# Optimization experiments

Hardware: AMD Instinct MI355X
Metric: run time of the kernel (lower is better)

The kernel has to match this reference:

```python
import jax, jax.numpy as jnp
from jax import lax
import numpy as np

D_MODEL = 1024
BATCH = 8
SEQ = 2048
DEPTH = 2
DEC_BATCH = 128
DEC_SEQ = 8

N_META = 16
N_MIXERS = 2
N_GDN_LAYERS = (DEPTH + 1) // 2
N_RWKV_LAYERS = DEPTH // 2
GDN_QK_HEADS = 8
GDN_V_HEADS = 16
GDN_HEAD_K = 128
GDN_HEAD_V = 128
GDN_KEY_DIM = GDN_QK_HEADS * GDN_HEAD_K
GDN_VALUE_DIM = GDN_V_HEADS * GDN_HEAD_V
GDN_CONV_DIM = 2 * GDN_KEY_DIM + GDN_VALUE_DIM
GDN_IN_DIM = GDN_CONV_DIM + GDN_VALUE_DIM + 2 * GDN_V_HEADS
CONV_W = 4
CHUNK = 64
RWKV_HEAD = 64
RWKV_HEADS = D_MODEL // RWKV_HEAD
DECAY_LORA = 64
A_LORA = 64
RMS_EPS = 1e-6
GN_EPS = 64e-5


def rmsnorm(x, w):
    xf = x.astype(jnp.float32)
    return xf * lax.rsqrt(jnp.mean(xf * xf, -1, keepdims=True) + RMS_EPS) * w.astype(jnp.float32)


def l2norm(x, eps=1e-6):
    return x * lax.rsqrt(jnp.sum(x * x, -1, keepdims=True) + eps)


def causal_conv(u, buf, w):
    T = u.shape[1]
    up = jnp.concatenate([buf.astype(u.dtype), u], 1)
    y = up[:, 0:T] * w[:, 0]
    for j in range(1, CONV_W):
        y = y + up[:, j:j + T] * w[:, j]
    return jax.nn.silu(y), up[:, up.shape[1] - (CONV_W - 1):]


def gdn_chunked(q, k, v, g, beta, S0, chunk):
    B, T, H, DK = q.shape
    DV = v.shape[-1]
    n = T // chunk

    def blocks(t):
        t = t.reshape((B, n, chunk) + t.shape[2:])
        return t.transpose((1, 0, 3, 2) + tuple(range(4, t.ndim)))

    q, k, v, g, beta = blocks(q), blocks(k), blocks(v), blocks(g), blocks(beta)
    gc = jnp.cumsum(g, axis=-1)
    causal = jnp.tril(jnp.ones((chunk, chunk), bool))
    strict = jnp.tril(jnp.ones((chunk, chunk), bool), -1)
    decay = jnp.exp(jnp.where(causal, gc[..., :, None] - gc[..., None, :], -jnp.inf))
    kb = k * beta[..., None]
    vb = v * beta[..., None]
    L = jnp.where(strict, jnp.einsum('nbhik,nbhjk->nbhij', kb, k) * decay, 0.0)
    A = L + jnp.eye(chunk, dtype=L.dtype)
    rhs = jnp.concatenate([vb, kb * jnp.exp(gc)[..., None]], -1)
    sol = lax.linalg.triangular_solve(A, rhs, left_side=True, lower=True, unit_diagonal=True)
    u, wk = sol[..., :DV], sol[..., DV:]
    attn = jnp.einsum('nbhik,nbhjk->nbhij', q, k) * decay
    g_last = gc[..., -1]
    k_dec = k * jnp.exp(g_last[..., None] - gc)[..., None]
    q_dec = q * jnp.exp(gc)[..., None]

    def step(S, inp):
        u_c, w_c, a_c, qd_c, kd_c, gl_c = inp
        v_new = u_c - jnp.einsum('bhck,bhkv->bhcv', w_c, S)
        o = jnp.einsum('bhck,bhkv->bhcv', qd_c, S) + jnp.einsum('bhij,bhjv->bhiv', a_c, v_new)
        S = S * jnp.exp(gl_c)[..., None, None] + jnp.einsum('bhck,bhcv->bhkv', kd_c, v_new)
        return S, o

    S, o = lax.scan(step, S0.astype(jnp.float32), (u, wk, attn, q_dec, k_dec, g_last))
    return o.transpose(1, 0, 3, 2, 4).reshape(B, T, H, DV), S


def gdn_mixer(xn, S0, conv_buf, w_in, conv_w, a_log, dt_bias, gn_w, w_out, segments):
    B, T, _ = xn.shape
    proj = xn @ w_in
    c1 = GDN_CONV_DIM
    c2 = c1 + GDN_VALUE_DIM
    c3 = c2 + GDN_V_HEADS
    qkv, z, b, a = proj[..., :c1], proj[..., c1:c2], proj[..., c2:c3], proj[..., c3:]
    qkv, new_buf = causal_conv(qkv, conv_buf, conv_w)
    rep = GDN_V_HEADS // GDN_QK_HEADS
    q = jnp.repeat(l2norm(qkv[..., :GDN_KEY_DIM].reshape(B, T, GDN_QK_HEADS, GDN_HEAD_K)), rep, axis=2) * (GDN_HEAD_K ** -0.5)
    k = jnp.repeat(l2norm(qkv[..., GDN_KEY_DIM:2 * GDN_KEY_DIM].reshape(B, T, GDN_QK_HEADS, GDN_HEAD_K)), rep, axis=2)
    v = qkv[..., 2 * GDN_KEY_DIM:].reshape(B, T, GDN_V_HEADS, GDN_HEAD_V)
    beta = jax.nn.sigmoid(b)
    g = -jnp.exp(a_log.astype(jnp.float32)) * jax.nn.softplus(a + dt_bias)
    S = S0
    outs = []
    start = 0
    for length, chunk in segments:
        o_seg, S = gdn_chunked(q[:, start:start + length], k[:, start:start + length], v[:, start:start + length],
                               g[:, start:start + length], beta[:, start:start + length], S, chunk)
        outs.append(o_seg)
        start += length
    o = jnp.concatenate(outs, 1)
    o = rmsnorm(o, gn_w) * jax.nn.silu(z.reshape(B, T, GDN_V_HEADS, GDN_HEAD_V))
    return o.reshape(B, T, GDN_VALUE_DIM) @ w_out, S, new_buf


def rwkv_mixer(xn, S0, shift_prev, mu, w_rkvz, w0, w1, w2, a0, a1, a2, k_k, k_a, r_k, lnx_w, lnx_b, w_o):
    B, T, D = xn.shape
    H, N = RWKV_HEADS, RWKV_HEAD
    xprev = jnp.concatenate([shift_prev[:, None].astype(jnp.float32), xn[:, :-1]], 1)
    xx = xprev - xn
    xs = xn[None] + xx[None] * mu[:, None, None, :]
    rkvz = jnp.einsum('sbtd,sde->sbte', xs[:4], w_rkvz)
    r, k, v, z = rkvz[0], rkvz[1], rkvz[2], rkvz[3]
    w = -jax.nn.softplus(-(w0 + jnp.tanh(xs[4] @ w1) @ w2)) - 0.5
    a = jax.nn.sigmoid(a0 + (xs[5] @ a1) @ a2)
    kk = l2norm((k * k_k).reshape(B, T, H, N))
    k = k * (1.0 + (a - 1.0) * k_a)
    decay = jnp.exp(-jnp.exp(w))
    hs = lambda t: t.reshape(B, T, H, N)
    r_h, k_h, v_h, a_h, d_h = hs(r), hs(k), hs(v), hs(a), hs(decay)
    b_h = kk * a_h
    tm = lambda t: t.transpose(1, 0, 2, 3)

    def step(S, inp):
        r_t, k_t, v_t, d_t, kk_t, b_t = inp
        S = (S * d_t[:, :, None, :]
             + jnp.einsum('bhvk,bhk->bhv', S, -kk_t)[..., None] * b_t[:, :, None, :]
             + v_t[..., None] * k_t[:, :, None, :])
        return S, jnp.einsum('bhvk,bhk->bhv', S, r_t)

    S, y = lax.scan(step, S0.astype(jnp.float32), (tm(r_h), tm(k_h), tm(v_h), tm(d_h), tm(kk), tm(b_h)))
    y = y.transpose(1, 0, 2, 3)
    mean = jnp.mean(y, -1, keepdims=True)
    var = jnp.mean(jnp.square(y - mean), -1, keepdims=True)
    y = (y - mean) * lax.rsqrt(var + GN_EPS) * lnx_w.reshape(H, N) + lnx_b.reshape(H, N)
    y = y + jnp.sum(r_h * k_h * r_k, -1, keepdims=True) * v_h
    y = y.reshape(B, T, D) * jax.nn.silu(z)
    return y @ w_o, S, xn[:, -1]


def trunk(x, gdn_S, gdn_conv, rwkv_S, rwkv_shift, norm_w, final_norm_w, gdn_p, rwkv_p, segments):
    new_gdn_S, new_gdn_conv, new_rwkv_S, new_rwkv_shift = [], [], [], []
    for i in range(DEPTH):
        xn = rmsnorm(x, norm_w[i])
        j = i // N_MIXERS
        if i % N_MIXERS == 0:
            out, S, buf = gdn_mixer(xn, gdn_S[j], gdn_conv[j], *[p[j] for p in gdn_p], segments)
            new_gdn_S.append(S)
            new_gdn_conv.append(buf)
        else:
            out, S, sh = rwkv_mixer(xn, rwkv_S[j], rwkv_shift[j], *[p[j] for p in rwkv_p])
            new_rwkv_S.append(S)
            new_rwkv_shift.append(sh)
        x = x + out.astype(x.dtype)
    y = rmsnorm(x, final_norm_w).astype(x.dtype)
    return y, jnp.stack(new_gdn_S), jnp.stack(new_gdn_conv), jnp.stack(new_rwkv_S), jnp.stack(new_rwkv_shift)


def setup_inputs(seed: int = 0) -> dict:
    key = jax.random.key(seed)
    ks = jax.random.split(key, 32)
    nrm = jax.random.normal
    uni = jax.random.uniform
    D = D_MODEL
    NA, NB = N_GDN_LAYERS, N_RWKV_LAYERS
    dt = jnp.exp(uni(ks[12], (NA, GDN_V_HEADS), minval=float(np.log(1e-3)), maxval=float(np.log(1e-1))))
    return {
        'x_prompt': nrm(ks[0], (BATCH, SEQ, D)),
        'x_sample': nrm(ks[1], (DEC_BATCH, DEC_SEQ, D)),
        'state_gdn': 0.05 * nrm(ks[2], (NA, DEC_BATCH, GDN_V_HEADS, GDN_HEAD_K, GDN_HEAD_V)),
        'state_gdn_conv': nrm(ks[3], (NA, DEC_BATCH, CONV_W - 1, GDN_CONV_DIM)),
        'state_rwkv': 0.1 * nrm(ks[4], (NB, DEC_BATCH, RWKV_HEADS, RWKV_HEAD, RWKV_HEAD)),
        'state_rwkv_shift': nrm(ks[5], (NB, DEC_BATCH, D)),
        'meta_tokens': nrm(ks[6], (N_META, D)),
        'norm_w': 1.0 + 0.01 * nrm(ks[7], (DEPTH, D)),
        'final_norm_w': 1.0 + 0.01 * nrm(ks[8], (D,)),
        'gdn_w_in': nrm(ks[9], (NA, D, GDN_IN_DIM)) * D ** -0.5,
        'gdn_conv_w': nrm(ks[10], (NA, GDN_CONV_DIM, CONV_W)) * CONV_W ** -0.5,
        'gdn_a_log': jnp.log(uni(ks[11], (NA, GDN_V_HEADS), minval=1.0, maxval=16.0)),
        'gdn_dt_bias': dt + jnp.log(-jnp.expm1(-dt)),
        'gdn_norm_w': 1.0 + 0.01 * nrm(ks[13], (NA, GDN_HEAD_V)),
        'gdn_w_out': nrm(ks[14], (NA, GDN_VALUE_DIM, D)) * GDN_VALUE_DIM ** -0.5,
        'rwkv_mu': uni(ks[15], (NB, 6, D)),
        'rwkv_w_rkvz': nrm(ks[16], (NB, 4, D, D)) * D ** -0.5,
        'rwkv_w0': uni(ks[17], (NB, D), minval=-6.0, maxval=-1.0),
        'rwkv_w1': 0.1 * nrm(ks[18], (NB, D, DECAY_LORA)) * D ** -0.5,
        'rwkv_w2': 0.1 * nrm(ks[19], (NB, DECAY_LORA, D)) * DECAY_LORA ** -0.5,
        'rwkv_a0': 0.1 * nrm(ks[20], (NB, D)),
        'rwkv_a1': nrm(ks[21], (NB, D, A_LORA)) * D ** -0.5,
        'rwkv_a2': 0.1 * nrm(ks[22], (NB, A_LORA, D)) * A_LORA ** -0.5,
        'rwkv_k_k': 0.85 + 0.05 * nrm(ks[23], (NB, D)),
        'rwkv_k_a': 1.0 + 0.05 * nrm(ks[24], (NB, D)),
        'rwkv_r_k': 0.1 * nrm(ks[25], (NB, RWKV_HEADS, RWKV_HEAD)),
        'rwkv_lnx_w': 1.0 + 0.01 * nrm(ks[26], (NB, D)),
        'rwkv_lnx_b': 0.01 * nrm(ks[27], (NB, D)),
        'rwkv_w_o': nrm(ks[28], (NB, D, D)) * D ** -0.5,
    }


def reference(x_prompt, x_sample, state_gdn, state_gdn_conv, state_rwkv, state_rwkv_shift,
              meta_tokens, norm_w, final_norm_w,
              gdn_w_in, gdn_conv_w, gdn_a_log, gdn_dt_bias, gdn_norm_w, gdn_w_out,
              rwkv_mu, rwkv_w_rkvz, rwkv_w0, rwkv_w1, rwkv_w2, rwkv_a0, rwkv_a1, rwkv_a2,
              rwkv_k_k, rwkv_k_a, rwkv_r_k, rwkv_lnx_w, rwkv_lnx_b, rwkv_w_o):
    gdn_p = (gdn_w_in, gdn_conv_w, gdn_a_log, gdn_dt_bias, gdn_norm_w, gdn_w_out)
    rwkv_p = (rwkv_mu, rwkv_w_rkvz, rwkv_w0, rwkv_w1, rwkv_w2, rwkv_a0, rwkv_a1, rwkv_a2,
              rwkv_k_k, rwkv_k_a, rwkv_r_k, rwkv_lnx_w, rwkv_lnx_b, rwkv_w_o)
    f32 = jnp.float32
    Bp, Tp, _ = x_prompt.shape
    meta = jnp.broadcast_to(meta_tokens.astype(x_prompt.dtype)[None], (Bp, N_META, D_MODEL))
    xp = jnp.concatenate([meta, x_prompt], 1)
    z_gdn = jnp.zeros((N_GDN_LAYERS, Bp, GDN_V_HEADS, GDN_HEAD_K, GDN_HEAD_V), f32)
    z_conv = jnp.zeros((N_GDN_LAYERS, Bp, CONV_W - 1, GDN_CONV_DIM), f32)
    z_rwkv = jnp.zeros((N_RWKV_LAYERS, Bp, RWKV_HEADS, RWKV_HEAD, RWKV_HEAD), f32)
    z_shift = jnp.zeros((N_RWKV_LAYERS, Bp, D_MODEL), f32)
    y_p, p_gdn, p_gdn_conv, p_rwkv, p_rwkv_shift = trunk(
# ... rest of the reference not shown
```

## Files before the change

### kernel.hip

```cpp
#include <hip/hip_runtime.h>
#include <hip/hip_cooperative_groups.h>
#include <cstdio>
#include <cstring>
namespace cg = cooperative_groups;

#ifndef MK_COOP
#define MK_COOP 1
#endif

typedef _Float16 h16;
typedef _Float16 h16x8 __attribute__((ext_vector_type(8)));
typedef _Float16 h16x4 __attribute__((ext_vector_type(4)));
typedef _Float16 h16x2 __attribute__((ext_vector_type(2)));
typedef float f32x4 __attribute__((ext_vector_type(4)));
typedef float f32x2 __attribute__((ext_vector_type(2)));

namespace pg8 {
#define PG8_LAS __attribute__((address_space(3)))
constexpr int BM = 256, BK = 64, HALF = 128, HTB = HALF * BK * 2, STAGE_BYTES = 8 * HTB, NXCD = 8, WGM = 8;
__host__ __device__ __forceinline__ int lds_byte(int r, int c) { const int st = (r >> 4) * 2 + (c >> 5), rr = r & 15, cc = c & 31, ob = rr * 64 + cc * 2; return st * 1024 + (ob ^ (((ob >> 9) & 1) << 5)); }
__host__ __device__ __forceinline__ void stage_rc(int b, int& R, int& C) { const int st = b / 1024, sb = b % 1024, swz = sb ^ (((sb >> 9) & 1) << 5); R = (st >> 1) * 16 + swz / 64; C = (st & 1) * 32 + (swz % 64) / 2; }
__host__ __device__ __forceinline__ int perm32(int rho) { const int n = rho >> 4, i = rho & 15; return 8 * (i >> 2) + 4 * n + (i & 3); }
struct Unit { int pm, pn; };
struct Gemm { const h16* A; const h16* Bt; int M, N, K; };
// ... 311 lines not shown
            for (int ai = 0; ai < 2; ++ai)
#pragma unroll
                for (int m = 0; m < 4; ++m) { float* rowp = ba + (size_t)(row0 + ai * 128 + m * 16) * 32 + 8 * fq;
                    *(f32x4*)rowp = acc[ai][0][m][0]; *(f32x4*)(rowp + 4) = acc[ai][0][m][1]; }
        }
    }
};
struct EpiH16 {
    static constexpr bool PERM = true;
    h16* O; int ld;
    __device__ __forceinline__ void operator()(const f32x4 (&acc)[2][2][4][2], const pg8::Unit& u, int wr, int wc, int fr, int fq) const {
        const int row0 = u.pm * 256 + wr * 64 + fr, col0 = u.pn * 256 + wc * 32 + 8 * fq;
#pragma unroll
        for (int ai = 0; ai < 2; ++ai)
#pragma unroll
            for (int m = 0; m < 4; ++m) { h16* rowp = O + (size_t)(row0 + ai * 128 + m * 16) * ld + col0;
#pragma unroll
                for (int bj = 0; bj < 2; ++bj) *(h16x8*)(rowp + bj * 128) = pack8(acc[ai][bj][m][0], acc[ai][bj][m][1]); }
    }
};
struct EpiResX {
    static constexpr bool PERM = false;
    const float* meta; const float* xpr; const float* xsm; float* O;
    __device__ __forceinline__ void operator()(const f32x4 (&acc)[2][2][4][2], const pg8::Unit& u, int wr, int wc, int fr, int fq) const {
        const int row0 = u.pm * 256 + wr * 64 + fr, col0 = u.pn * 256 + wc * 32 + 4 * fq;
#pragma unroll
        for (int ai = 0; ai < 2; ++ai)
#pragma unroll
            for (int m = 0; m < 4; ++m) { const int row = row0 + ai * 128 + m * 16; if (row >= NR) continue;
                const float* xp;
                if (row < NPR) { const int b = row / TP, t = row - b * TP; xp = t < 16 ? meta + (size_t)t * DM : xpr + ((size_t)b * 2048 + (t - 16)) * DM; } else xp = xsm + (size_t)(row - NPR) * DM;
                xp += col0; float* rowp = O + (size_t)row * DM + col0;
#pragma unroll
                for (int bj = 0; bj < 2; ++bj)
#pragma unroll
                    for (int n = 0; n < 2; ++n) *(f32x4*)(rowp + bj * 128 + n * 16) = *(const f32x4*)(xp + bj * 128 + n * 16) + acc[ai][bj][m][n]; }
    }
};
struct EpiResB {
    static constexpr bool PERM = false;
    const float* base; float* O;
    __device__ __forceinline__ void operator()(const f32x4 (&acc)[2][2][4][2], const pg8::Unit& u, int wr, int wc, int fr, int fq) const {
        const int row0 = u.pm * 256 + wr * 64 + fr, col0 = u.pn * 256 + wc * 32 + 4 * fq;
#pragma unroll
        for (int ai = 0; ai < 2; ++ai)
#pragma unroll
            for (int m = 0; m < 4; ++m) { const int row = row0 + ai * 128 + m * 16; if (row >= NR) continue;
                const float* xp = base + (size_t)row * DM + col0; float* rowp = O + (size_t)row * DM + col0;
#pragma unroll
                for (int bj = 0; bj < 2; ++bj)
#pragma unroll
                    for (int n = 0; n < 2; ++n) *(f32x4*)(rowp + bj * 128 + n * 16) = *(const f32x4*)(xp + bj * 128 + n * 16) + acc[ai][bj][m][n]; }
    }
};
struct EpiG {
    static constexpr bool PERM = true;
    h16* rkvz; h16* lh;
    __device__ __forceinline__ void operator()(const f32x4 (&acc)[2][2][4][2], const pg8::Unit& u, int wr, int wc, int fr, int fq) const {
        const int s = u.pm / MT, i = u.pm - s * MT, row0 = i * 256 + wr * 64 + fr;
        if (s < 4) {
            h16* base = rkvz + (size_t)s * MP * 1024; const int col0 = (u.pn - 4 * s) * 256 + wc * 32 + 8 * fq;
#pragma unroll
            for (int ai = 0; ai < 2; ++ai)
#pragma unroll
                for (int m = 0; m < 4; ++m) { h16* rowp = base + (size_t)(row0 + ai * 128 + m * 16) * 1024 + col0;
#pragma unroll
                    for (int bj = 0; bj < 2; ++bj) *(h16x8*)(rowp + bj * 128) = pack8(acc[ai][bj][m][0], acc[ai][bj][m][1]); }
        } else if (wc < 2) {
            const int cb = (s == 4 ? 0 : 64) + wc * 32 + 8 * fq;
#pragma unroll
            for (int ai = 0; ai < 2; ++ai)
#pragma unroll
                for (int m = 0; m < 4; ++m) { h16* rowp = lh + (size_t)(row0 + ai * 128 + m * 16) * 256;
                    f32x4 v0 = acc[ai][0][m][0], v1 = acc[ai][0][m][1];
                    if (s == 4) {
#pragma unroll
                        for (int j = 0; j < 4; ++j) { v0[j] = tanhf(v0[j]); v1[j] = tanhf(v1[j]); } }
                    *(h16x8*)(rowp + cb) = pack8(v0, v1);
                    *(h16x8*)(rowp + 128 + cb) = pack8((f32x4){0.f, 0.f, 0.f, 0.f}, (f32x4){0.f, 0.f, 0.f, 0.f}); }
        }
    }
};
struct OrderG {
    pg8::StaticOrder so; int G, c;
    __device__ void init(int G_, int c_) { so.init(4 * MT * 256, 1024, G_, c_); G = G_; c = c_; }
    __device__ bool next(int i, pg8::Unit& u) const {
        long L = (long)i * G + c;
        if (L < 4 * MT * 4) { pg8::Unit v; so.next(i, v); u.pm = v.pm; u.pn = (v.pm / MT) * 4 + v.pn; return true; }
        L -= 4 * MT * 4; if (L >= 2 * MT) return false;
        const int s = 4 + (int)(L / MT), ii = (int)(L % MT); u.pm = s * MT + ii; u.pn = 12 + s; return true;
    }
};

__device__ __forceinline__ void phase_conv(const Args& a, float* ldsf) {
    const int tid = threadIdx.x, lane = tid & 63, wid = tid >> 6;
    const h16* pre = (const h16*)(a.ws + WS_QKVPRE); h16* qkv = (h16*)(a.ws + WS_QKV);
    const float* ba = (const float*)(a.ws + WS_BA); float* gb = (float*)(a.ws + WS_GB);
    const float* cst = a.in[I_SGC];
    for (int i = tid; i < 4096; i += NTHREADS) { const f32x4 w = *(const f32x4*)(a.in[I_CW] + (size_t)i * 4); ldsf[i] = w[0]; ldsf[4096 + i] = w[1]; ldsf[8192 + i] = w[2]; ldsf[12288 + i] = w[3]; }
    __syncthreads();
    for (int row = blockIdx.x * 8 + wid; row < NR; row += gridDim.x * 8) {
        int b, t; bool samp; row_bt(row, b, t, samp);
        for (int half = 0; half < 2; ++half) {
            h16x8 x[4][4];
#pragma unroll
            for (int sg = 0; sg < 4; ++sg) {
                const int c0 = (half * 4 + sg) * 512 + lane * 8;
#pragma unroll
                for (int jj = 0; jj < 4; ++jj) {
                    const int idx = t + jj;
                    if (idx >= 3) x[sg][jj] = *(const h16x8*)(pre + (size_t)(row - 3 + jj) * 4096 + c0);
                    else if (samp) { const float* bp = cst + ((size_t)b * 3 + idx) * 4096 + c0; const f32x4 p0 = *(const f32x4*)bp, p1 = *(const f32x4*)(bp + 4); x[sg][jj] = pack8(p0, p1); }
                    else x[sg][jj] = pack8((f32x4){0.f, 0.f, 0.f, 0.f}, (f32x4){0.f, 0.f, 0.f, 0.f});
                }
            }
#pragma unroll
            for (int sg = 0; sg < 4; ++sg) {
                const int seg = half * 4 + sg, c0 = seg * 512 + lane * 8;
                float y[8];
#pragma unroll
                for (int j = 0; j < 8; ++j) y[j] = 0.f;
#pragma unroll
                for (int jj = 0; jj < 4; ++jj) { const f32x4 w0 = *(const f32x4*)(ldsf + jj * 4096 + c0), w1 = *(const f32x4*)(ldsf + jj * 4096 + c0 + 4);
#pragma unroll
                    for (int j = 0; j < 4; ++j) { y[j] += (float)x[sg][jj][j] * w0[j]; y[4 + j] += (float)x[sg][jj][4 + j] * w1[j]; } }
                float ss = 0.f;
#pragma unroll
                for (int j = 0; j < 8; ++j) { y[j] = siluf_(y[j]); ss += y[j] * y[j]; }
                float sc = 1.0f;
                if (seg < 4) { ss = red16(ss); sc = rsqrtf(ss + 1e-6f) * (seg < 2 ? 0.08838834764831845f : 1.0f); }
                h16x8 o;
#pragma unroll
                for (int j = 0; j < 8; ++j) o[j] = (h16)(y[j] * sc);
                *(h16x8*)(qkv + (size_t)row * 4096 + c0) = o;
                float* cso = nullptr;
                if (!samp && t >= TP - 3) cso = a.out + O_PGC + ((size_t)b * 3 + (t - (TP - 3))) * 4096 + c0;
                if (samp && t >= 5) cso = a.out + O_SGC + ((size_t)b * 3 + (t - 5)) * 4096 + c0;
                if (cso) { const h16x8 u = x[sg][3]; *(f32x4*)cso = (f32x4){(float)u[0], (float)u[1], (float)u[2], (float)u[3]}; *(f32x4*)(cso + 4) = (f32x4){(float)u[4], (float)u[5], (float)u[6], (float)u[7]}; }
            }
        }
        if (lane < 16) {
            const float bv = ba[(size_t)row * 32 + lane], av = ba[(size_t)row * 32 + 16 + lane];
            gb[(size_t)row * 32 + lane] = sigmoidf_(bv);
            gb[(size_t)row * 32 + 16 + lane] = -expf(a.in[I_ALOG][lane]) * softplusf_(av + a.in[I_DTB][lane]);
        }
    }
}

__device__ __forceinline__ void phase_gdn_scan(const Args& a, float* ldsf) {
    const int tid = threadIdx.x;
    const int vl = tid >> 3, kq = tid & 7;
    const h16* qkv = (const h16*)(a.ws + WS_QKV); const float* gb = (const float*)(a.ws + WS_GB); h16* obuf = (h16*)(a.ws + WS_OBUF);
    const int stt = tid >> 6, sp = tid & 63;
    for (int it = 256 + blockIdx.x; it < 256 + 4096; it += gridDim.x) {
        const bool samp = it >= 256; const int q = samp ? it - 256 : it;
        const int seq = q >> 1, vhalf = q & 1, b = seq >> 4, hv = seq & 15, hq = hv >> 1;
        const int T = samp ? 8 : TP, row0 = samp ? NPR + b * 8 : b * TP;
        const int v = vhalf * 64 + vl;
        float S[16];
        if (samp) { const float* spp = a.in[I_SG] + ((size_t)(b * 16 + hv) * 128 + kq * 16) * 128 + v;
#pragma unroll
            for (int i = 0; i < 16; ++i) S[i] = spp[(size_t)i * 128]; }
        else {
#pragma unroll
            for (int i = 0; i < 16; ++i) S[i] = 0.f; }
        h16x4 pqk; h16 pv; float pg = 0.f, pb = 0.f;
        { const h16* rp = qkv + (size_t)(row0 + stt) * 4096;
          pqk = *(const h16x4*)(rp + (sp < 32 ? hq * 128 + sp * 4 : 1024 + hq * 128 + (sp - 32) * 4)); pv = rp[2048 + hv * 128 + vhalf * 64 + sp];
          if (tid < 8) { pb = gb[(size_t)(row0 + tid) * 32 + hv]; pg = gb[(size_t)(row0 + tid) * 32 + 16 + hv]; } }
        __syncthreads();
        int cur = 0;
        for (int t0 = 0; t0 < T; t0 += 8) {
            float* Lb = ldsf + cur * 2576;
            *(f32x4*)(Lb + (sp < 32 ? 0 : 1024) + stt * 128 + (sp & 31) * 4) = (f32x4){(float)pqk[0], (float)pqk[1], (float)pqk[2], (float)pqk[3]};
            Lb[2048 + stt * 64 + sp] = (float)pv;
            if (tid < 8) { Lb[2560 + tid] = fexp_(pg); Lb[2568 + tid] = pb; }
            __syncthreads();
            if (t0 + 8 < T) { const h16* rp = qkv + (size_t)(row0 + t0 + 8 + stt) * 4096;
                pqk = *(const h16x4*)(rp + (sp < 32 ? hq * 128 + sp * 4 : 1024 + hq * 128 + (sp - 32) * 4)); pv = rp[2048 + hv * 128 + vhalf * 64 + sp];
                if (tid < 8) { pb = gb[(size_t)(row0 + t0 + 8 + tid) * 32 + hv]; pg = gb[(size_t)(row0 + t0 + 8 + tid) * 32 + 16 + hv]; } }
#pragma unroll 2
            for (int tt = 0; tt < 8; ++tt) {
                const float al = Lb[2560 + tt], be = Lb[2568 + tt], vv = Lb[2048 + tt * 64 + vl];
                const f32x4* kp = (const f32x4*)(Lb + 1024 + tt * 128 + kq * 16); const f32x4* qp = (const f32x4*)(Lb + tt * 128 + kq * 16);
                float kr[16];
                float dot = 0.f;
#pragma unroll
                for (int i = 0; i < 4; ++i) { const f32x4 kv = kp[i]; kr[4 * i] = kv[0]; kr[4 * i + 1] = kv[1]; kr[4 * i + 2] = kv[2]; kr[4 * i + 3] = kv[3]; }
#pragma unroll
                for (int i = 0; i < 16; ++i) dot += kr[i] * S[i];
                dot = red8(dot);
                const float c = be * (vv - al * dot);
                float od = 0.f;
#pragma unroll
                for (int i = 0; i < 4; ++i) { const f32x4 qv = qp[i];
#pragma unroll
                    for (int j = 0; j < 4; ++j) { const float s = al * S[4 * i + j] + kr[4 * i + j] * c; S[4 * i + j] = s; od += qv[j] * s; } }
                od = red8(od);
                if (kq == 0) obuf[(size_t)(row0 + t0 + tt) * 2048 + hv * 128 + v] = (h16)od;
            }
            cur ^= 1;
        }
        float* so = a.out + (samp ? O_SG : O_PG) + ((size_t)(b * 16 + hv) * 128 + kq * 16) * 128 + v;
#pragma unroll
        for (int i = 0; i < 16; ++i) so[(size_t)i * 128] = S[i];
    }
}

__device__ __forceinline__ void phase_gdn_pre(const Args& a, float* ldsf) {
    const int tid = threadIdx.x, hb = tid >> 8, ht = tid & 255, hw = ht >> 6, l = tid & 63, lr = l & 15, lq = l >> 4;
    const h16* qkv = (const h16*)(a.ws + WS_QKV); const float* gb = (const float*)(a.ws + WS_GB);
    h16* UT = (h16*)(a.ws + WS_UT); h16* WW = (h16*)(a.ws + WS_WW); h16* AQ = (h16*)(a.ws + WS_AQ); float* GC = (float*)(a.ws + WS_GC);
    float* Am = ldsf + hb * 4352;
    float* gs = Am + 4096, *bs = Am + 4160, *gcs = Am + 4224;
    const int niter = (NITEM + gridDim.x * 2 - 1) / (gridDim.x * 2);
    for (int n = 0; n < niter; ++n) {
        const int itm = (n * gridDim.x + blockIdx.x) * 2 + hb;
        const bool valid = itm < NITEM;
        const int seq = valid ? itm / NCH : 0, c = valid ? itm - seq * NCH : 0, b = seq >> 4, hv = seq & 15, hq = hv >> 1;
        const int rowb = b * TP + 64 * c, nval = (TP - 64 * c) < 64 ? (TP - 64 * c) : 64;
        const int ib = hw;
        h16x8 aq[4], ak[4], kf[4][4]; h16x2 xr[32]; float gv = 0.f, bv = 0.f;
#pragma unroll
        for (int ks = 0; ks < 4; ++ks) { aq[ks] = *(const h16x8*)(qkv + (size_t)(rowb + 16 * ib + lr) * 4096 + hq * 128 + 32 * ks + 8 * lq); ak[ks] = *(const h16x8*)(qkv + (size_t)(rowb + 16 * ib + lr) * 4096 + 1024 + hq * 128 + 32 * ks + 8 * lq);
#pragma unroll
            for (int jb = 0; jb < 4; ++jb) kf[jb][ks] = *(const h16x8*)(qkv + (size_t)(rowb + 16 * jb + lr) * 4096 + 1024 + hq * 128 + 32 * ks + 8 * lq); }
        { const h16* xp = qkv + (size_t)rowb * 4096 + (ht < 128 ? 2048 + hv * 128 + ht : 1024 + hq * 128 + (ht - 128));
#pragma unroll
          for (int i = 0; i < 32; ++i) { xr[i][0] = xp[(size_t)(2 * i) * 4096]; xr[i][1] = xp[(size_t)(2 * i + 1) * 4096]; } }
        if (ht < 64 && ht < nval) { gv = gb[(size_t)(rowb + ht) * 32 + 16 + hv]; bv = gb[(size_t)(rowb + ht) * 32 + hv]; }
        __syncthreads();
        if (ht < 64) { gs[ht] = gv; bs[ht] = bv; }
        __syncthreads();
        if (ht < 64) { float sgc = 0.f;
#pragma unroll
            for (int j4 = 0; j4 < 16; ++j4) { const f32x4 g4 = *(const f32x4*)(gs + 4 * j4);
#pragma unroll
                for (int jj = 0; jj < 4; ++jj) sgc += (4 * j4 + jj <= ht) ? g4[jj] : 0.f; }
            gcs[ht] = sgc; if (valid) GC[(size_t)itm * 64 + ht] = sgc; }
        __syncthreads();
        if (valid) {
            float gci[4], bei[4];
#pragma unroll
            for (int r = 0; r < 4; ++r) { gci[r] = gcs[16 * ib + 4 * lq + r]; bei[r] = bs[16 * ib + 4 * lq + r]; }
#pragma unroll
            for (int jb = 0; jb < 4; ++jb) {
                h16* aqp = AQ + (size_t)itm * 4096 + (size_t)(16 * ib + 4 * lq) * 64 + 16 * jb + lr;
                if (jb > ib) {
#pragma unroll
                    for (int r = 0; r < 4; ++r) aqp[r * 64] = (h16)0.f;
                } else {
                    f32x4 ckk = (f32x4){0.f, 0.f, 0.f, 0.f}, cqk = (f32x4){0.f, 0.f, 0.f, 0.f};
#pragma unroll
                    for (int ks = 0; ks < 4; ++ks) {
                        ckk = __builtin_amdgcn_mfma_f32_16x16x32_f16(ak[ks], kf[jb][ks], ckk, 0, 0, 0); cqk = __builtin_amdgcn_mfma_f32_16x16x32_f16(aq[ks], kf[jb][ks], cqk, 0, 0, 0); }
                    const int j = 16 * jb + lr; const float gcj = gcs[j];
#pragma unroll
                    for (int r = 0; r < 4; ++r) { const int i = 16 * ib + 4 * lq + r; const float dec = fexp_(gci[r] - gcj);
                        Am[i * 64 + j] = (j < i) ? bei[r] * ckk[r] * dec : 0.f;
                        aqp[r * 64] = (h16)((j <= i) ? cqk[r] * dec : 0.f); }
                }
            }
        }
        __syncthreads();
        if (valid) {
            float x[64];
            if (ht < 128) {
#pragma unroll
                for (int i = 0; i < 64; ++i) x[i] = (float)xr[i >> 1][i & 1] * bs[i]; }
            else {
#pragma unroll
                for (int i = 0; i < 64; ++i) x[i] = (float)xr[i >> 1][i & 1] * bs[i] * fexp_(gcs[i]); }
            {
                f32x4 ab0[8], ab1[8];
#define SUB_LOAD(dst, i, c) do { _Pragma("unroll") for (int v_ = 0; v_ < 8; ++v_) if (32 * (c) + 4 * v_ < (i)) dst[v_] = *(const f32x4*)(Am + (i) * 64 + 32 * (c) + 4 * v_); } while (0)
#define SUB_FMA(src, i, c) do { _Pragma("unroll") for (int v_ = 0; v_ < 8; ++v_) { const int j_ = 32 * (c) + 4 * v_; \
                    if (j_ < (i))     a0 = __builtin_fmaf(src[v_][0], x[j_], a0); if (j_ + 1 < (i)) a1 = __builtin_fmaf(src[v_][1], x[j_ + 1], a1); \
                    if (j_ + 2 < (i)) a2 = __builtin_fmaf(src[v_][2], x[j_ + 2], a2); if (j_ + 3 < (i)) a3 = __builtin_fmaf(src[v_][3], x[j_ + 3], a3); } } while (0)
                SUB_LOAD(ab0, 1, 0);
#pragma unroll
                for (int i = 1; i < 33; i += 2) {
                    { float a0 = 0.f, a1 = 0.f, a2 = 0.f, a3 = 0.f; SUB_LOAD(ab1, i + 1, 0); __builtin_amdgcn_sched_barrier(0); SUB_FMA(ab0, i, 0); x[i] -= (a0 + a1) + (a2 + a3); }
                    { float a0 = 0.f, a1 = 0.f, a2 = 0.f, a3 = 0.f; SUB_LOAD(ab0, i + 2, 0); __builtin_amdgcn_sched_barrier(0); SUB_FMA(ab1, i + 1, 0); x[i + 1] -= (a0 + a1) + (a2 + a3); }
                }
#pragma unroll
                for (int i = 33; i < 64; ++i) {
                    float a0 = 0.f, a1 = 0.f, a2 = 0.f, a3 = 0.f;
                    SUB_LOAD(ab1, i, 1); __builtin_amdgcn_sched_barrier(0); SUB_FMA(ab0, i, 0);
                    if (i + 1 < 64) SUB_LOAD(ab0, i + 1, 0);
                    __builtin_amdgcn_sched_barrier(0); SUB_FMA(ab1, i, 1);
                    x[i] -= (a0 + a1) + (a2 + a3);
                }
#undef SUB_LOAD
#undef SUB_FMA
            }
            if (ht < 128) { h16* up = UT + (size_t)itm * 8192 + (size_t)ht * 64;
#pragma unroll
                for (int i8 = 0; i8 < 8; ++i8) { h16x8 o;
#pragma unroll
                    for (int jj = 0; jj < 8; ++jj) o[jj] = (h16)x[8 * i8 + jj];
                    *(h16x8*)(up + 8 * i8) = o; } }
            else { h16* wp = WW + (size_t)itm * 8192 + (ht - 128);
#pragma unroll
                for (int i = 0; i < 64; ++i) wp[(size_t)i * 128] = (h16)x[i]; }
        }
    }
}

__device__ __forceinline__ void phase_gdn_chunk_scan(const Args& a, unsigned char* smem) {
    const int tid = threadIdx.x, wid = tid >> 6, l = tid & 63, lr = l & 15, lq = l >> 4;
    const int ib = wid & 3, vp = wid >> 2;
    const h16* qkv = (const h16*)(a.ws + WS_QKV);
    const h16* UT = (const h16*)(a.ws + WS_UT); const h16* WW = (const h16*)(a.ws + WS_WW); const h16* AQ = (const h16*)(a.ws + WS_AQ); const float* GC = (const float*)(a.ws + WS_GC);
    h16* obuf = (h16*)(a.ws + WS_OBUF);
    h16* ST = (h16*)smem;
    h16* vnT = ST + 64 * 136;
    h16* vsT = vnT + 64 * 72;
    h16* kT = vsT + 64 * 72;
    for (int it = blockIdx.x; it < 256; it += gridDim.x) {
        const int seq = it >> 1, vhalf = it & 1, b = seq >> 4, hv = seq & 15, hq = hv >> 1, v0 = vhalf * 64;
        __syncthreads();
        for (int e = tid; e < 64 * 136 / 8; e += NTHREADS) *(h16x8*)(ST + e * 8) = pack8((f32x4){0.f, 0.f, 0.f, 0.f}, (f32x4){0.f, 0.f, 0.f, 0.f});
        f32x4 Sacc[4];
#pragma unroll
        for (int vt = 0; vt < 4; ++vt) Sacc[vt] = (f32x4){0.f, 0.f, 0.f, 0.f};
        h16x8 wf[4], qf[4], af[2], ks0, ks1; h16x4 ut[2]; f32x4 gcr; float gl;
        const int si = tid >> 3, skg = tid & 7;
#define GDN_LOAD(c) do { const int itm_ = seq * NCH + (c); const int rowb_ = b * TP + 64 * (c); \
            _Pragma("unroll") for (int ks = 0; ks < 4; ++ks) { wf[ks] = *(const h16x8*)(WW + (size_t)itm_ * 8192 + (size_t)(16 * ib + lr) * 128 + 32 * ks + 8 * lq); \
                qf[ks] = *(const h16x8*)(qkv + (size_t)(rowb_ + 16 * ib + lr) * 4096 + hq * 128 + 32 * ks + 8 * lq); } \
            _Pragma("unroll") for (int k2 = 0; k2 < 2; ++k2) af[k2] = *(const h16x8*)(AQ + (size_t)itm_ * 4096 + (size_t)(16 * ib + lr) * 64 + 32 * k2 + 8 * lq); \
            _Pragma("unroll") for (int vt = 0; vt < 2; ++vt) ut[vt] = *(const h16x4*)(UT + (size_t)itm_ * 8192 + (size_t)(v0 + 16 * (2 * vp + vt) + lr) * 64 + 16 * ib + 4 * lq); \
            gcr = *(const f32x4*)(GC + (size_t)itm_ * 64 + 16 * ib + 4 * lq); gl = GC[(size_t)itm_ * 64 + 63]; \
            { const h16* kp_ = qkv + (size_t)(rowb_ + si) * 4096 + 1024 + hq * 128 + 16 * skg; ks0 = *(const h16x8*)kp_; ks1 = *(const h16x8*)(kp_ + 8); } } while (0)
        GDN_LOAD(0);
        for (int c = 0; c < NCH; ++c) {
            const int rowb = b * TP + 64 * c, nval = (TP - 64 * c) < 64 ? (TP - 64 * c) : 64;
            __syncthreads();
#pragma unroll
            for (int jj = 0; jj < 8; ++jj) { kT[(16 * skg + jj) * 72 + si] = ks0[jj]; kT[(16 * skg + 8 + jj) * 72 + si] = ks1[jj]; }
            f32x4 c1[2], c2[2];
#pragma unroll
            for (int vt = 0; vt < 2; ++vt) { c1[vt] = (f32x4){0.f, 0.f, 0.f, 0.f}; c2[vt] = (f32x4){0.f, 0.f, 0.f, 0.f}; }
#pragma unroll
            for (int vt = 0; vt < 2; ++vt)
#pragma unroll
                for (int ks = 0; ks < 4; ++ks) { const h16x8 bf = *(const h16x8*)(ST + (16 * (2 * vp + vt) + lr) * 136 + 32 * ks + 8 * lq);
                    c1[vt] = __builtin_amdgcn_mfma_f32_16x16x32_f16(wf[ks], bf, c1[vt], 0, 0, 0); c2[vt] = __builtin_amdgcn_mfma_f32_16x16x32_f16(qf[ks], bf, c2[vt], 0, 0, 0); }
            const float egl = fexp_(gl);
            f32x4 eg, es;
#pragma unroll
            for (int r = 0; r < 4; ++r) { eg[r] = fexp_(gcr[r]); es[r] = fexp_(gl - gcr[r]); }
#pragma unroll
            for (int vt = 0; vt < 2; ++vt) { h16x4 vn, vs;
#pragma unroll
                for (int r = 0; r < 4; ++r) { const float x = (float)ut[vt][r] - c1[vt][r]; vn[r] = (h16)x; vs[r] = (h16)(x * es[r]); }
                *(h16x4*)(vnT + (16 * (2 * vp + vt) + lr) * 72 + 16 * ib + 4 * lq) = vn; *(h16x4*)(vsT + (16 * (2 * vp + vt) + lr) * 72 + 16 * ib + 4 * lq) = vs; }
            const h16x8 afc0 = af[0], afc1 = af[1];
            __syncthreads();
            if (c + 1 < NCH) GDN_LOAD(c + 1);
#pragma unroll
            for (int vt = 0; vt < 2; ++vt) {
                f32x4 c3 = (f32x4){0.f, 0.f, 0.f, 0.f};
                c3 = __builtin_amdgcn_mfma_f32_16x16x32_f16(afc0, *(const h16x8*)(vnT + (16 * (2 * vp + vt) + lr) * 72 + 8 * lq), c3, 0, 0, 0);
                c3 = __builtin_amdgcn_mfma_f32_16x16x32_f16(afc1, *(const h16x8*)(vnT + (16 * (2 * vp + vt) + lr) * 72 + 32 + 8 * lq), c3, 0, 0, 0);
#pragma unroll
                for (int r = 0; r < 4; ++r) { const int i = 16 * ib + 4 * lq + r;
                    if (i < nval) obuf[(size_t)(rowb + i) * 2048 + hv * 128 + v0 + 16 * (2 * vp + vt) + lr] = (h16)(eg[r] * c2[vt][r] + c3[r]); }
            }
            const h16x8 ka0 = *(const h16x8*)(kT + (16 * wid + lr) * 72 + 8 * lq), ka1 = *(const h16x8*)(kT + (16 * wid + lr) * 72 + 32 + 8 * lq);
#pragma unroll
            for (int vt = 0; vt < 4; ++vt) {
                Sacc[vt] = Sacc[vt] * egl;
                Sacc[vt] = __builtin_amdgcn_mfma_f32_16x16x32_f16(ka0, *(const h16x8*)(vsT + (16 * vt + lr) * 72 + 8 * lq), Sacc[vt], 0, 0, 0);
                Sacc[vt] = __builtin_amdgcn_mfma_f32_16x16x32_f16(ka1, *(const h16x8*)(vsT + (16 * vt + lr) * 72 + 32 + 8 * lq), Sacc[vt], 0, 0, 0);
                h16x4 sh;
#pragma unroll
                for (int r = 0; r < 4; ++r) sh[r] = (h16)Sacc[vt][r];
                *(h16x4*)(ST + (16 * vt + lr) * 136 + 16 * wid + 4 * lq) = sh;
            }
        }
#undef GDN_LOAD
        float* so = a.out + O_PG + ((size_t)(b * 16 + hv) * 128 + 16 * wid + 4 * lq) * 128 + v0 + lr;
#pragma unroll
        for (int vt = 0; vt < 4; ++vt)
#pragma unroll
            for (int r = 0; r < 4; ++r) so[(size_t)r * 128 + 16 * vt] = Sacc[vt][r];
    }
}

__device__ __forceinline__ void phase_gdn_gate(const Args& a) {
    const int lane = threadIdx.x & 63, wid = threadIdx.x >> 6;
    const h16* obuf = (const h16*)(a.ws + WS_OBUF); const h16* z = (const h16*)(a.ws + WS_Z); h16* og = (h16*)(a.ws + WS_OG);
    const f32x4 gw0 = *(const f32x4*)(a.in[I_GNW] + (lane & 15) * 8), gw1 = *(const f32x4*)(a.in[I_GNW] + (lane & 15) * 8 + 4);
    for (int row = blockIdx.x * 8 + wid; row < NR; row += gridDim.x * 8) {
        f32x4 o0[4], o1[4]; h16x8 zz[4], oh[4];
#pragma unroll
        for (int j = 0; j < 4; ++j) { const size_t e = (size_t)row * 2048 + j * 512 + lane * 8; oh[j] = *(const h16x8*)(obuf + e); zz[j] = *(const h16x8*)(z + e); }
#pragma unroll
        for (int j = 0; j < 4; ++j) { o0[j] = (f32x4){(float)oh[j][0], (float)oh[j][1], (float)oh[j][2], (float)oh[j][3]}; o1[j] = (f32x4){(float)oh[j][4], (float)oh[j][5], (float)oh[j][6], (float)oh[j][7]}; }
#pragma unroll
        for (int j = 0; j < 4; ++j) {
            const float ss = red16(sq4(o0[j]) + sq4(o1[j]));
            const float sc = rsqrtf(ss * (1.0f / 128.0f) + 1e-6f);
            h16x8 r;
#pragma unroll
            for (int i = 0; i < 4; ++i) { r[i] = (h16)(o0[j][i] * sc * gw0[i] * siluf_((float)zz[j][i])); r[4 + i] = (h16)(o1[j][i] * sc * gw1[i] * siluf_((float)zz[j][4 + i])); }
            *(h16x8*)(og + (size_t)row * 2048 + j * 512 + lane * 8) = r;
        }
    }
}

__device__ __forceinline__ void phase_shift(const Args& a) {
    const int lane = threadIdx.x & 63, wid = threadIdx.x >> 6;
    const float* x1 = (const float*)(a.ws + WS_X1); h16* xs = (h16*)(a.ws + WS_XS);
    const float* nw = a.in[I_NW] + DM; const float* mu = a.in[I_MU];
    for (int pr = blockIdx.x * 8 + wid; pr < NR / 2; pr += gridDim.x * 8) {
        const int row = pr * 2;
        int b, t; bool samp; row_bt(row, b, t, samp);
        f32x4 xa[4], xb[4], xp[4];
#pragma unroll
        for (int i = 0; i < 4; ++i) { xa[i] = *(const f32x4*)(x1 + (size_t)row * DM + i * 256 + lane * 4); xb[i] = *(const f32x4*)(x1 + (size_t)(row + 1) * DM + i * 256 + lane * 4); }
        if (t > 0) {
#pragma unroll
            for (int i = 0; i < 4; ++i) xp[i] = *(const f32x4*)(x1 + (size_t)(row - 1) * DM + i * 256 + lane * 4); }
        else if (samp) {
#pragma unroll
            for (int i = 0; i < 4; ++i) xp[i] = *(const f32x4*)(a.in[I_SRS] + (size_t)b * DM + i * 256 + lane * 4); }
        else {
#pragma unroll
            for (int i = 0; i < 4; ++i) xp[i] = (f32x4){0.f, 0.f, 0.f, 0.f}; }
        float sa = 0.f, sb = 0.f, sp = 0.f;
#pragma unroll
        for (int i = 0; i < 4; ++i) { sa += sq4(xa[i]); sb += sq4(xb[i]); sp += sq4(xp[i]); }
        sa = wsum(sa); sb = wsum(sb);
        const float ca = rsqrtf(sa * (1.0f / 1024.0f) + 1e-6f), cb = rsqrtf(sb * (1.0f / 1024.0f) + 1e-6f);
        float cp = 1.0f;
        if (t > 0) { sp = wsum(sp); cp = rsqrtf(sp * (1.0f / 1024.0f) + 1e-6f); }
#pragma unroll
        for (int i = 0; i < 4; ++i) { const f32x4 w = *(const f32x4*)(nw + i * 256 + lane * 4); xa[i] = xa[i] * ca * w; xb[i] = xb[i] * cb * w; if (t > 0) xp[i] = xp[i] * cp * w; }
        for (int s = 0; s < 6; ++s) {
#pragma unroll
            for (int i = 0; i < 4; ++i) { const f32x4 m = *(const f32x4*)(mu + (size_t)s * DM + i * 256 + lane * 4);
                const f32x4 r0 = xa[i] + (xp[i] - xa[i]) * m, r1 = xb[i] + (xa[i] - xb[i]) * m;
                h16x4 o0, o1; o0[0] = (h16)r0[0]; o0[1] = (h16)r0[1]; o0[2] = (h16)r0[2]; o0[3] = (h16)r0[3]; o1[0] = (h16)r1[0]; o1[1] = (h16)r1[1]; o1[2] = (h16)r1[2]; o1[3] = (h16)r1[3];
// ... 263 lines not shown
```

Measured before the change: 2.026 ms.

## Block the triangular solve with an MFMA off-diagonal update and specialise the decode scan

The forward-substitution triangular solve in the GDN pre-phase is split into two 32-row halves. The off-diagonal 32x32 block update now runs as fp16 MFMA through a new LDS staging area (XT), so only the two diagonal blocks stay scalar. Separately, the per-token scan loop handles only the 8-token sample sequences. It drops the prompt path and prefetches the next item's state and inputs while computing, and it writes one output per lane via a select instead of one predicated store per token. This raises LDS use per half-block and rounds the intermediate update to fp16, which costs precision.

```diff
diff --git a/kernel.hip b/kernel.hip
--- a/kernel.hip
+++ b/kernel.hip
@@ -487,66 +487,64 @@
     const int vl = tid >> 3, kq = tid & 7;
     const h16* qkv = (const h16*)(a.ws + WS_QKV); const float* gb = (const float*)(a.ws + WS_GB); h16* obuf = (h16*)(a.ws + WS_OBUF);
     const int stt = tid >> 6, sp = tid & 63;
-    for (int it = 256 + blockIdx.x; it < 256 + 4096; it += gridDim.x) {
-        const bool samp = it >= 256; const int q = samp ? it - 256 : it;
-        const int seq = q >> 1, vhalf = q & 1, b = seq >> 4, hv = seq & 15, hq = hv >> 1;
-        const int T = samp ? 8 : TP, row0 = samp ? NPR + b * 8 : b * TP;
-        const int v = vhalf * 64 + vl;
+    float Sn[16]; h16x4 pqk = {}; h16 pv = (h16)0.f; float pg = 0.f, pb = 0.f;
+#define GS_FETCH(itx) do { const int q_ = (itx), seq_ = q_ >> 1, vh_ = q_ & 1, b_ = seq_ >> 4, hv_ = seq_ & 15, hq_ = hv_ >> 1; const int r0_ = NPR + b_ * 8; \
+        const float* spp_ = a.in[I_SG] + ((size_t)(b_ * 16 + hv_) * 128 + kq * 16) * 128 + vh_ * 64 + vl; \
+        _Pragma("unroll") for (int i = 0; i < 16; ++i) Sn[i] = spp_[(size_t)i * 128]; \
+        const h16* rp_ = qkv + (size_t)(r0_ + stt) * 4096; \
+        pqk = *(const h16x4*)(rp_ + (sp < 32 ? hq_ * 128 + sp * 4 : 1024 + hq_ * 128 + (sp - 32) * 4)); pv = rp_[2048 + hv_ * 128 + vh_ * 64 + sp]; \
+        if (tid < 8) { pb = gb[(size_t)(r0_ + tid) * 32 + hv_]; pg = gb[(size_t)(r0_ + tid) * 32 + 16 + hv_]; } } while (0)
+    int it = blockIdx.x;
+    if (it < 4096) GS_FETCH(it);
+    int cur = 0;
+    for (; it < 4096; it += gridDim.x) {
+        const int seq = it >> 1, vhalf = it & 1, b = seq >> 4, hv = seq & 15;
+        const int row0 = NPR + b * 8, v = vhalf * 64 + vl;
         float S[16];
-        if (samp) { const float* spp = a.in[I_SG] + ((size_t)(b * 16 + hv) * 128 + kq * 16) * 128 + v;
-#pragma unroll
-            for (int i = 0; i < 16; ++i) S[i] = spp[(size_t)i * 128]; }
-        else {
-#pragma unroll
-            for (int i = 0; i < 16; ++i) S[i] = 0.f; }
-        h16x4 pqk; h16 pv; float pg = 0.f, pb = 0.f;
-        { const h16* rp = qkv + (size_t)(row0 + stt) * 4096;
-          pqk = *(const h16x4*)(rp + (sp < 32 ? hq * 128 + sp * 4 : 1024 + hq * 128 + (sp - 32) * 4)); pv = rp[2048 + hv * 128 + vhalf * 64 + sp];
-          if (tid < 8) { pb = gb[(size_t)(row0 + tid) * 32 + hv]; pg = gb[(size_t)(row0 + tid) * 32 + 16 + hv]; } }
+#pragma unroll
+        for (int i = 0; i < 16; ++i) S[i] = Sn[i];
+        float* Lb = ldsf + cur * 2576;
+        *(f32x4*)(Lb + (sp < 32 ? 0 : 1024) + stt * 128 + (sp & 31) * 4) = (f32x4){(float)pqk[0], (float)pqk[1], (float)pqk[2], (float)pqk[3]};
+        Lb[2048 + stt * 64 + sp] = (float)pv;
+        if (tid < 8) { Lb[2560 + tid] = fexp_(pg); Lb[2568 + tid] = pb; }
         __syncthreads();
-        int cur = 0;
-        for (int t0 = 0; t0 < T; t0 += 8) {
-            float* Lb = ldsf + cur * 2576;
-            *(f32x4*)(Lb + (sp < 32 ? 0 : 1024) + stt * 128 + (sp & 31) * 4) = (f32x4){(float)pqk[0], (float)pqk[1], (float)pqk[2], (float)pqk[3]};
-            Lb[2048 + stt * 64 + sp] = (float)pv;
-            if (tid < 8) { Lb[2560 + tid] = fexp_(pg); Lb[2568 + tid] = pb; }
-            __syncthreads();
-            if (t0 + 8 < T) { const h16* rp = qkv + (size_t)(row0 + t0 + 8 + stt) * 4096;
-                pqk = *(const h16x4*)(rp + (sp < 32 ? hq * 128 + sp * 4 : 1024 + hq * 128 + (sp - 32) * 4)); pv = rp[2048 + hv * 128 + vhalf * 64 + sp];
-                if (tid < 8) { pb = gb[(size_t)(row0 + t0 + 8 + tid) * 32 + hv]; pg = gb[(size_t)(row0 + t0 + 8 + tid) * 32 + 16 + hv]; } }
+        if (it + (int)gridDim.x < 4096) GS_FETCH(it + gridDim.x);
+        float osel = 0.f;
 #pragma unroll 2
-            for (int tt = 0; tt < 8; ++tt) {
-                const float al = Lb[2560 + tt], be = Lb[2568 + tt], vv = Lb[2048 + tt * 64 + vl];
-                const f32x4* kp = (const f32x4*)(Lb + 1024 + tt * 128 + kq * 16); const f32x4* qp = (const f32x4*)(Lb + tt * 128 + kq * 16);
-                float kr[16];
-                float dot = 0.f;
-#pragma unroll
-                for (int i = 0; i < 4; ++i) { const f32x4 kv = kp[i]; kr[4 * i] = kv[0]; kr[4 * i + 1] = kv[1]; kr[4 * i + 2] = kv[2]; kr[4 * i + 3] = kv[3]; }
-#pragma unroll
-                for (int i = 0; i < 16; ++i) dot += kr[i] * S[i];
-                dot = red8(dot);
-                const float c = be * (vv - al * dot);
-                float od = 0.f;
-#pragma unroll
-                for (int i = 0; i < 4; ++i) { const f32x4 qv = qp[i];
-#pragma unroll
-                    for (int j = 0; j < 4; ++j) { const float s = al * S[4 * i + j] + kr[4 * i + j] * c; S[4 * i + j] = s; od += qv[j] * s; } }
-                od = red8(od);
-                if (kq == 0) obuf[(size_t)(row0 + t0 + tt) * 2048 + hv * 128 + v] = (h16)od;
-            }
-            cur ^= 1;
-        }
-        float* so = a.out + (samp ? O_SG : O_PG) + ((size_t)(b * 16 + hv) * 128 + kq * 16) * 128 + v;
+        for (int tt = 0; tt < 8; ++tt) {
+            const float al = Lb[2560 + tt], be = Lb[2568 + tt], vv = Lb[2048 + tt * 64 + vl];
+            const f32x4* kp = (const f32x4*)(Lb + 1024 + tt * 128 + kq * 16); const f32x4* qp = (const f32x4*)(Lb + tt * 128 + kq * 16);
+            float kr[16];
+            float d0 = 0.f, d1 = 0.f;
+#pragma unroll
+            for (int i = 0; i < 4; ++i) { const f32x4 kv = kp[i]; kr[4 * i] = kv[0]; kr[4 * i + 1] = kv[1]; kr[4 * i + 2] = kv[2]; kr[4 * i + 3] = kv[3]; }
+#pragma unroll
+            for (int i = 0; i < 16; i += 2) { d0 = __builtin_fmaf(kr[i], S[i], d0); d1 = __builtin_fmaf(kr[i + 1], S[i + 1], d1); }
+            const float dot = red8(d0 + d1);
+            const float c = be * (vv - al * dot);
+            float o0 = 0.f, o1 = 0.f;
+#pragma unroll
+            for (int i = 0; i < 4; ++i) { const f32x4 qv = qp[i];
+#pragma unroll
+                for (int j = 0; j < 4; ++j) { const float s_ = al * S[4 * i + j] + kr[4 * i + j] * c; S[4 * i + j] = s_; if (j & 1) o1 = __builtin_fmaf(qv[j], s_, o1); else o0 = __builtin_fmaf(qv[j], s_, o0); } }
+            const float od = red8(o0 + o1);
+            osel = (kq == tt) ? od : osel;
+        }
+        obuf[(size_t)(row0 + kq) * 2048 + hv * 128 + v] = (h16)osel;
+        float* so = a.out + O_SG + ((size_t)(b * 16 + hv) * 128 + kq * 16) * 128 + v;
 #pragma unroll
         for (int i = 0; i < 16; ++i) so[(size_t)i * 128] = S[i];
-    }
+        cur ^= 1;
+    }
+#undef GS_FETCH
 }
 
 __device__ __forceinline__ void phase_gdn_pre(const Args& a, float* ldsf) {
     const int tid = threadIdx.x, hb = tid >> 8, ht = tid & 255, hw = ht >> 6, l = tid & 63, lr = l & 15, lq = l >> 4;
     const h16* qkv = (const h16*)(a.ws + WS_QKV); const float* gb = (const float*)(a.ws + WS_GB);
     h16* UT = (h16*)(a.ws + WS_UT); h16* WW = (h16*)(a.ws + WS_WW); h16* AQ = (h16*)(a.ws + WS_AQ); float* GC = (float*)(a.ws + WS_GC);
-    float* Am = ldsf + hb * 4352;
+    float* Am = ldsf + hb * 9472;
+    h16* XT = (h16*)(Am + 4352);
     float* gs = Am + 4096, *bs = Am + 4160, *gcs = Am + 4224;
     const int niter = (NITEM + gridDim.x * 2 - 1) / (gridDim.x * 2);
     for (int n = 0; n < niter; ++n) {
@@ -608,24 +606,53 @@
                 for (int i = 0; i < 64; ++i) x[i] = (float)xr[i >> 1][i & 1] * bs[i] * fexp_(gcs[i]); }
             {
                 f32x4 ab0[8], ab1[8];
-#define SUB_LOAD(dst, i, c) do { _Pragma("unroll") for (int v_ = 0; v_ < 8; ++v_) if (32 * (c) + 4 * v_ < (i)) dst[v_] = *(const f32x4*)(Am + (i) * 64 + 32 * (c) + 4 * v_); } while (0)
-#define SUB_FMA(src, i, c) do { _Pragma("unroll") for (int v_ = 0; v_ < 8; ++v_) { const int j_ = 32 * (c) + 4 * v_; \
+#define SUB_LOAD(dst, i, jlo) do { _Pragma("unroll") for (int v_ = 0; v_ < 8; ++v_) if ((jlo) + 4 * v_ < (i)) dst[v_] = *(const f32x4*)(Am + (i) * 64 + (jlo) + 4 * v_); } while (0)
+#define SUB_FMA(src, i, jlo) do { _Pragma("unroll") for (int v_ = 0; v_ < 8; ++v_) { const int j_ = (jlo) + 4 * v_; \
                     if (j_ < (i))     a0 = __builtin_fmaf(src[v_][0], x[j_], a0); if (j_ + 1 < (i)) a1 = __builtin_fmaf(src[v_][1], x[j_ + 1], a1); \
                     if (j_ + 2 < (i)) a2 = __builtin_fmaf(src[v_][2], x[j_ + 2], a2); if (j_ + 3 < (i)) a3 = __builtin_fmaf(src[v_][3], x[j_ + 3], a3); } } while (0)
                 SUB_LOAD(ab0, 1, 0);
 #pragma unroll
-                for (int i = 1; i < 33; i += 2) {
+                for (int i = 1; i < 31; i += 2) {
                     { float a0 = 0.f, a1 = 0.f, a2 = 0.f, a3 = 0.f; SUB_LOAD(ab1, i + 1, 0); __builtin_amdgcn_sched_barrier(0); SUB_FMA(ab0, i, 0); x[i] -= (a0 + a1) + (a2 + a3); }
                     { float a0 = 0.f, a1 = 0.f, a2 = 0.f, a3 = 0.f; SUB_LOAD(ab0, i + 2, 0); __builtin_amdgcn_sched_barrier(0); SUB_FMA(ab1, i + 1, 0); x[i + 1] -= (a0 + a1) + (a2 + a3); }
                 }
-#pragma unroll
-                for (int i = 33; i < 64; ++i) {
-                    float a0 = 0.f, a1 = 0.f, a2 = 0.f, a3 = 0.f;
-                    SUB_LOAD(ab1, i, 1); __builtin_amdgcn_sched_barrier(0); SUB_FMA(ab0, i, 0);
-                    if (i + 1 < 64) SUB_LOAD(ab0, i + 1, 0);
-                    __builtin_amdgcn_sched_barrier(0); SUB_FMA(ab1, i, 1);
-                    x[i] -= (a0 + a1) + (a2 + a3);
+                { float a0 = 0.f, a1 = 0.f, a2 = 0.f, a3 = 0.f; SUB_FMA(ab0, 31, 0); x[31] -= (a0 + a1) + (a2 + a3); }
+                {
+#pragma unroll
+                    for (int i8 = 0; i8 < 4; ++i8) { h16x8 o;
+#pragma unroll
+                        for (int jj = 0; jj < 8; ++jj) o[jj] = (h16)x[8 * i8 + jj];
+                        *(h16x8*)(XT + ht * 40 + 8 * i8) = o; }
+                    h16x8 afr[2];
+#pragma unroll
+                    for (int rt = 0; rt < 2; ++rt) { const f32x4 p0 = *(const f32x4*)(Am + (32 + 16 * rt + lr) * 64 + 8 * lq), p1 = *(const f32x4*)(Am + (32 + 16 * rt + lr) * 64 + 8 * lq + 4); afr[rt] = pack8(p0, p1); }
+                    __builtin_amdgcn_fence(__ATOMIC_RELEASE, "wavefront");
+                    __builtin_amdgcn_wave_barrier();
+                    f32x4 cc[2][4];
+#pragma unroll
+                    for (int ct = 0; ct < 4; ++ct) { const h16x8 bf = *(const h16x8*)(XT + (64 * hw + 16 * ct + lr) * 40 + 8 * lq);
+#pragma unroll
+                        for (int rt = 0; rt < 2; ++rt) cc[rt][ct] = __builtin_amdgcn_mfma_f32_16x16x32_f16(afr[rt], bf, (f32x4){0.f, 0.f, 0.f, 0.f}, 0, 0, 0); }
+                    __builtin_amdgcn_wave_barrier();
+#pragma unroll
+                    for (int ct = 0; ct < 4; ++ct)
+#pragma unroll
+                        for (int rt = 0; rt < 2; ++rt) { h16x4 o; o[0] = (h16)cc[rt][ct][0]; o[1] = (h16)cc[rt][ct][1]; o[2] = (h16)cc[rt][ct][2]; o[3] = (h16)cc[rt][ct][3];
+                            *(h16x4*)(XT + (64 * hw + 16 * ct + lr) * 40 + 16 * rt + 4 * lq) = o; }
+                    __builtin_amdgcn_fence(__ATOMIC_RELEASE, "wavefront");
+                    __builtin_amdgcn_wave_barrier();
+#pragma unroll
+                    for (int i8 = 0; i8 < 4; ++i8) { const h16x8 cv = *(const h16x8*)(XT + ht * 40 + 8 * i8);
+#pragma unroll
+                        for (int jj = 0; jj < 8; ++jj) x[32 + 8 * i8 + jj] -= (float)cv[jj]; }
                 }
+                SUB_LOAD(ab0, 33, 32);
+#pragma unroll
+                for (int i = 33; i < 63; i += 2) {
+                    { float a0 = 0.f, a1 = 0.f, a2 = 0.f, a3 = 0.f; SUB_LOAD(ab1, i + 1, 32); __builtin_amdgcn_sched_barrier(0); SUB_FMA(ab0, i, 32); x[i] -= (a0 + a1) + (a2 + a3); }
+                    { float a0 = 0.f, a1 = 0.f, a2 = 0.f, a3 = 0.f; SUB_LOAD(ab0, i + 2, 32); __builtin_amdgcn_sched_barrier(0); SUB_FMA(ab1, i + 1, 32); x[i + 1] -= (a0 + a1) + (a2 + a3); }
+                }
+                { float a0 = 0.f, a1 = 0.f, a2 = 0.f, a3 = 0.f; SUB_FMA(ab0, 63, 32); x[63] -= (a0 + a1) + (a2 + a3); }
 #undef SUB_LOAD
 #undef SUB_FMA
             }
```

After: 1.952 ms. -3.7%, faster.
